# Kernel tuning notes

Measured on AMD Instinct MI355X. Metric: run time of the kernel, lower is better.

Reference implementation:

```python
import jax
import jax.numpy as jnp
from jax import lax

D_MODEL = 1024
BATCH = 2
SEQ = 8192
DEPTH = 2

GRID_W = 64
CTX_LEN = 256
N_MOD = 9
D_FF = ((8 * D_MODEL // 3 + 127) // 128) * 128
EPS = 1e-6

N_GROUPS = 4
GROUP_W = D_MODEL // N_GROUPS
MIX_W = N_GROUPS * GROUP_W

CONV_K = 31
LN_EPS = 1e-5
LRU_BLOCKS = 4
LRU_CONV_K = 4
LRU_C = 8.0
RWKV_HEAD = 64
RWKV_HEADS = GROUP_W // RWKV_HEAD
DECAY_LORA = 64
AAA_LORA = 64
GATE_LORA = 128
GN_EPS = 64e-5
QK_NOPE = 64
QK_ROPE = 32
V_HEAD = 64
MLA_HEADS = GROUP_W // V_HEAD
Q_LORA = 256
KV_LORA = 128
ROPE_BASE = 10000.0
Q_BLOCK = 128
SM_SCALE = (QK_NOPE + QK_ROPE) ** -0.5

A_COLS = 2 * GROUP_W
B_COLS = 2 * GROUP_W
C_COLS = 3 * GROUP_W + DECAY_LORA + AAA_LORA + GATE_LORA
D_COLS = Q_LORA + KV_LORA + QK_ROPE
IN_COLS = A_COLS + B_COLS + C_COLS + D_COLS
IN_SPLITS = (A_COLS, A_COLS + B_COLS, A_COLS + B_COLS + C_COLS)
RWKV_SPLITS = (GROUP_W, 2 * GROUP_W, 3 * GROUP_W, 3 * GROUP_W + DECAY_LORA,
               3 * GROUP_W + DECAY_LORA + AAA_LORA)


def rms_norm(x, gain=None):
    xf = x.astype(jnp.float32)
    y = xf * lax.rsqrt(jnp.mean(xf * xf, axis=-1, keepdims=True) + EPS)
    if gain is not None:
        y = y * gain.astype(jnp.float32)
    return y.astype(x.dtype)


def layer_norm(x, gain, bias):
    xf = x.astype(jnp.float32)
    mu = jnp.mean(xf, axis=-1, keepdims=True)
    var = jnp.mean(jnp.square(xf - mu), axis=-1, keepdims=True)
    y = (xf - mu) * lax.rsqrt(var + LN_EPS)
    return (y * gain.astype(jnp.float32) + bias.astype(jnp.float32)).astype(x.dtype)


def group_norm_heads(y, gain, bias):
    yf = y.astype(jnp.float32)
    mu = jnp.mean(yf, axis=-1, keepdims=True)
    var = jnp.mean(jnp.square(yf - mu), axis=-1, keepdims=True)
    yn = (yf - mu) * lax.rsqrt(var + GN_EPS)
    g = gain.astype(jnp.float32).reshape(RWKV_HEADS, RWKV_HEAD)
    b = bias.astype(jnp.float32).reshape(RWKV_HEADS, RWKV_HEAD)
    return (yn * g + b).astype(y.dtype)


def l2_normalize(t):
    tf = t.astype(jnp.float32)
    return (tf * lax.rsqrt(jnp.maximum(jnp.sum(tf * tf, axis=-1, keepdims=True), 1e-24))).astype(t.dtype)


def modulate(x, shift, scale):
    return rms_norm(x) * (1 + scale) + shift


def swiglu(h, w13, w2):
    gate, up = jnp.split(h @ w13, 2, axis=-1)
    return (jax.nn.silu(gate) * up) @ w2


def depthwise_conv(x, w, b, pad_left, pad_right):
    y = lax.conv_general_dilated(
        x, w[:, None, :].astype(x.dtype), window_strides=(1,),
        padding=((pad_left, pad_right),), dimension_numbers=('NWC', 'WIO', 'NWC'),
        feature_group_count=x.shape[-1])
    return y + b


def token_shift(u, mu_prev, mu_next):
    zero = jnp.zeros_like(u[:, :1])
    prev = jnp.concatenate([zero, u[:, :-1]], axis=1)
    nxt = jnp.concatenate([u[:, 1:], zero], axis=1)
    return u + mu_prev * (prev - u) + mu_next * (nxt - u)


def linear_scan(a, b, h0, reverse):
    def combine(e1, e2):
        a1, b1 = e1
        a2, b2 = e2
        return a1 * a2, a2 * b1 + b2
    a_cum, h = lax.associative_scan(combine, (a, b), reverse=reverse, axis=1)
    return h + a_cum * h0[:, None, :]


def wkv7_scan(r, decay, k, v, kk, b, s0, reverse):
    def step(s, inp):
        r_t, w_t, k_t, v_t, kk_t, b_t = inp
        sa = jnp.einsum('bhvk,bhk->bhv', s, kk_t)
        s = s * w_t[:, :, None, :] - sa[..., None] * b_t[:, :, None, :] + v_t[..., None] * k_t[:, :, None, :]
        return s, jnp.einsum('bhvk,bhk->bhv', s, r_t)
    xs = tuple(jnp.moveaxis(t, 1, 0) for t in (r, decay, k, v, kk, b))
    s_final, ys = lax.scan(step, s0, xs, reverse=reverse)
    return jnp.moveaxis(ys, 0, 1), s_final


def axial_rope_tables(t_len, dtype):
    t = jnp.arange(t_len, dtype=jnp.int32)
    rows = (t // GRID_W).astype(jnp.float32)
    cols = (t % GRID_W).astype(jnp.float32)
    n_freq = QK_ROPE // 4
    inv_freq = ROPE_BASE ** (-jnp.arange(n_freq, dtype=jnp.float32) / n_freq)
    ang = jnp.stack([rows[:, None] * inv_freq, cols[:, None] * inv_freq], axis=1)
    ang = jnp.concatenate([ang, ang], axis=-1).reshape(t_len, QK_ROPE)
    return jnp.cos(ang).astype(dtype), jnp.sin(ang).astype(dtype)


def apply_rope(x, cos, sin):
    xs = x.reshape(x.shape[:-1] + (2, 2, QK_ROPE // 4))
    rot = jnp.stack([-xs[..., 1, :], xs[..., 0, :]], axis=-2).reshape(x.shape)
    return x * cos + rot * sin


def conformer_conv(u, dw_w, dw_b, ln_g, ln_b):
    val, gate = jnp.split(u, 2, axis=-1)
    z = val * jax.nn.sigmoid(gate)
    z = depthwise_conv(z, dw_w, dw_b, CONV_K // 2, CONV_K // 2)
    return jax.nn.silu(layer_norm(z, ln_g, ln_b))


def rglru_mixer(u, uc, need_ctx_out, conv_w, conv_b, w_a, b_a, w_x, b_x, lam):
    pad_l = LRU_CONV_K // 2
    pad_r = LRU_CONV_K - 1 - pad_l

    def prepare(v):
        xb, gb = jnp.split(v, 2, axis=-1)
        return depthwise_conv(xb, conv_w, conv_b, pad_l, pad_r), gb

    def gates(xv, d):
        xh = xv.reshape(xv.shape[:-1] + (LRU_BLOCKS, GROUP_W // LRU_BLOCKS))
        r = jax.nn.sigmoid(jnp.einsum('bthi,hij->bthj', xh, w_a[d]).reshape(xv.shape) + b_a[d])
        i = jax.nn.sigmoid(jnp.einsum('bthi,hij->bthj', xh, w_x[d]).reshape(xv.shape) + b_x[d])
        log_a = -LRU_C * r * jax.nn.softplus(-lam[d])
        return jnp.exp(log_a), jnp.sqrt(-jnp.expm1(2 * log_a)) * (i * xv)

    xl, gl = prepare(u)
    xc, gc = prepare(uc)
    outs_l, outs_c = [], []
    for d, rev in ((0, False), (1, True)):
        a_c, b_c = gates(xc, d)
        h_c = linear_scan(a_c, b_c, jnp.zeros_like(xc[:, 0]), rev)
        h_final = h_c[:, 0] if rev else h_c[:, -1]
        a_l, b_l = gates(xl, d)
        outs_l.append(linear_scan(a_l, b_l, h_final, rev))
        outs_c.append(h_c)
    y_l = (outs_l[0] + outs_l[1]) * jax.nn.gelu(gl)
    y_c = (outs_c[0] + outs_c[1]) * jax.nn.gelu(gc) if need_ctx_out else None
    return y_l, y_c


def rwkv7_mixer(u, uc, need_ctx_out, mu_prev, mu_next, w0, w_up, a0, a_up, g_up,
                k_k, k_a, r_k, gn_g, gn_b):
    def heads(t):
        return t.reshape(t.shape[:-1] + (RWKV_HEADS, RWKV_HEAD))

    def prepare(v):
        v = token_shift(v, mu_prev, mu_next)
        r, k, val, wd, ad, gd = jnp.split(v, RWKV_SPLITS, axis=-1)
        return heads(r), k, heads(val), jnp.tanh(wd), ad, gd, l2_normalize(heads(k * k_k))

    def run(p, d, reverse, s0):
        r, k, v, wd, ad, _, kk = p
        decay = jnp.exp(-jnp.exp(-jax.nn.softplus(-(w0[d] + wd @ w_up[d])) - 0.5))
        a = jax.nn.sigmoid(a0[d] + ad @ a_up[d])
        k_d = heads(k * (1 + (a - 1) * k_a))
        y, s = wkv7_scan(r, heads(decay), k_d, v, kk, kk * heads(a), s0, reverse)
        bonus = jnp.sum(r * k_d * r_k, axis=-1, keepdims=True) * v
        return y, bonus, s

    def readout(p, ys, bonuses):
        g = jax.nn.sigmoid(p[5]) @ g_up
        o = group_norm_heads(ys[0] + ys[1], gn_g, gn_b) + bonuses[0] + bonuses[1]
        return o.reshape(o.shape[:-2] + (GROUP_W,)) * g

    p_l = prepare(u)
    p_c = prepare(uc)
    s0 = jnp.zeros((u.shape[0], RWKV_HEADS, RWKV_HEAD, RWKV_HEAD), u.dtype)
    ys_l, bs_l, ys_c, bs_c = [], [], [], []
    for d, rev in ((0, False), (1, True)):
        y_c, b_c, s_c = run(p_c, d, rev, s0)
        y_l, b_l, _ = run(p_l, d, rev, s_c)
        ys_l.append(y_l)
        bs_l.append(b_l)
        ys_c.append(y_c)
        bs_c.append(b_c)
    out_l = readout(p_l, ys_l, bs_l)
    out_c = readout(p_c, ys_c, bs_c) if need_ctx_out else None
    return out_l, out_c


def mla_mixer(u, uc, need_ctx_out, q_norm, w_uq, kv_norm, w_ukv, cos, sin):
    def queries(v):
        cq = v[..., :Q_LORA]
        return (rms_norm(cq, q_norm) @ w_uq).reshape(v.shape[:2] + (MLA_HEADS, QK_NOPE + QK_ROPE))

    def keys_values(v):
        ckv = v[..., Q_LORA:Q_LORA + KV_LORA]
        k_rope = v[..., Q_LORA + KV_LORA:]
        kv = (rms_norm(ckv, kv_norm) @ w_ukv).reshape(v.shape[:2] + (MLA_HEADS, QK_NOPE + V_HEAD))
        return kv[..., :QK_NOPE], kv[..., QK_NOPE:], k_rope

    def assemble_k(k_nope, k_rope):
        k_rope = jnp.broadcast_to(k_rope[:, :, None, :], k_nope.shape[:-1] + (QK_ROPE,))
        return jnp.concatenate([k_nope, k_rope], axis=-1)

    def attend(q, k, v):
        s = jnp.einsum('bqhd,bkhd->bhqk', q, k, preferred_element_type=jnp.float32) * SM_SCALE
        p = jax.nn.softmax(s, axis=-1).astype(v.dtype)
        return jnp.einsum('bhqk,bkhd->bqhd', p, v)

    q = queries(u)
    q = jnp.concatenate([q[..., :QK_NOPE],
                         apply_rope(q[..., QK_NOPE:], cos[:, None, :], sin[:, None, :])], axis=-1)
    k_nope, v, k_rope = keys_values(u)
    k = assemble_k(k_nope, apply_rope(k_rope, cos, sin))
    k_nope_c, v_c, k_rope_c = keys_values(uc)
    k_c = assemble_k(k_nope_c, k_rope_c)
    k_all = jnp.concatenate([k, k_c], axis=1)
    v_all = jnp.concatenate([v, v_c], axis=1)
    bsz, t_len = q.shape[0], q.shape[1]
    q_blocks = jnp.moveaxis(q.reshape(bsz, t_len // Q_BLOCK, Q_BLOCK, MLA_HEADS, QK_NOPE + QK_ROPE), 1, 0)
    o = lax.map(lambda qb: attend(qb, k_all, v_all), q_blocks)
    o = jnp.moveaxis(o, 0, 1).reshape(bsz, t_len, MLA_HEADS * V_HEAD)
    o_c = None
    if need_ctx_out:
        o_c = attend(queries(uc), k_c, v_c).reshape(bsz, uc.shape[1], MLA_HEADS * V_HEAD)
    return o, o_c


def setup_inputs(seed: int = 0) -> dict:
    key = jax.random.key(seed)
    keys = list(jax.random.split(key, 48))

    def nrm(shape, scale):
        return jax.random.normal(keys.pop(), shape, jnp.float32) * scale

# ... rest of the reference not shown
```

## Files before the change

### kernel.hip

```cpp
#include <hip/hip_runtime.h>
#include <hip/hip_cooperative_groups.h>
#include <cstdio>
#include <cstdint>
namespace cg = cooperative_groups;
namespace pg8 {
#define PG8_LAS __attribute__((address_space(3)))
typedef unsigned short bf16_t;
typedef short bf16x8 __attribute__((ext_vector_type(8)));
typedef float f32x4 __attribute__((ext_vector_type(4)));
typedef unsigned u32x4 __attribute__((ext_vector_type(4)));
constexpr int BM = 256, BK = 64, HALF = 128, HTB = HALF * BK * 2  , STAGE_BYTES = 8 * HTB, NXCD = 8, WGM = 8;

__host__ __device__ __forceinline__ int lds_byte(int r, int c) { const int st = (r >> 4) * 2 + (c >> 5), rr = r & 15, cc = c & 31, ob = rr * 64 + cc * 2; return st * 1024 + (ob ^ (((ob >> 9) & 1) << 5)); }
__host__ __device__ __forceinline__ void stage_rc(int b, int& R, int& C) { const int st = b / 1024, sb = b % 1024, swz = sb ^ (((sb >> 9) & 1) << 5); R = (st >> 1) * 16 + swz / 64; C = (st & 1) * 32 + (swz % 64) / 2; }
__host__ __device__ __forceinline__ int perm32(int rho) { const int n = rho >> 4, i = rho & 15; return 8 * (i >> 2) + 4 * n + (i & 3); }

struct Unit { int pm, pn; };
struct Gemm { const bf16_t* A; const bf16_t* Bt; int M, N, K; };

struct StaticOrder {
    int nM, nN, nwg, G, c;
    __host__ __device__ void init(int M, int N, int G_, int c_) { nM = M / BM; nN = N / BM; nwg = nM * nN; G = G_; c = c_; }
    __host__ __device__ bool next(int i, Unit& u) const {
        const long L = (long)i * G + c; if (L >= nwg) return false;
// ... 129 lines not shown
}

using pg8::f32x4; using pg8::bf16x8;
typedef unsigned short bf16;
typedef unsigned v4u __attribute__((ext_vector_type(4)));
typedef unsigned v2u __attribute__((ext_vector_type(2)));
typedef short s16x4 __attribute__((ext_vector_type(4)));

constexpr int DM = 1024, TLEN = 8192, CTXL = 256, TT = 8448, NLAT = 16384, NR = 16896, DFF = 2816, UC = 2560, NTILE = 528;
constexpr int NSEG = 64, SEGLEN = 132;
constexpr size_t MiB = 1u << 20;
constexpr size_t A8 = (size_t)NR * 256 * 2;
constexpr size_t OFF_MOD = 0, MOD_BYTES = 256 * 1024;
constexpr size_t OFF_XCTX = MiB / 4, OFF_XMY = 2 * MiB + MiB / 4, OFF_HU = 35 * MiB + MiB / 4, OFF_W = 126 * MiB, OFF_MIX = 167 * MiB, OFF_PR = 266 * MiB;
constexpr size_t W_13A = OFF_W, W_2A = OFF_W + 11 * MiB, W_13B = OFF_W + 16 * MiB + MiB / 2, W_2B = OFF_W + 27 * MiB + MiB / 2,
                 W_IN = OFF_W + 33 * MiB, W_OUT = OFF_W + 38 * MiB, W_UQ = OFF_W + 40 * MiB, W_UKV = OFF_W + 40 * MiB + 256 * 1024,
                 W_WUP = OFF_W + 40 * MiB + 384 * 1024, W_AUP = W_WUP + 65536, W_GUP = W_AUP + 65536, W_LWA = W_GUP + 65536, W_LWX = W_LWA + 65536;
constexpr size_t M_QB = OFF_MIX, M_KB = OFF_MIX + 12976128, M_VT = OFF_MIX + 25952256;
constexpr size_t M_LR0 = OFF_PR, M_LIX0 = OFF_PR + 2 * A8;
constexpr size_t M_SEGA = OFF_HU + 83 * MiB, M_SEGB = M_SEGA + MiB + MiB / 4, M_H0 = M_SEGB + MiB + MiB / 4;
constexpr size_t M_RR = OFF_MIX, M_KK = OFF_MIX + A8, M_VV = OFF_MIX + 2 * A8, M_WW = OFF_MIX + 3 * A8, M_BB = OFF_MIX + 7 * A8, M_KD = OFF_MIX + 9 * A8, M_GC = OFF_MIX + 11 * A8;
constexpr size_t M_YS = OFF_HU, M_PL = OFF_HU + 33 * MiB, M_SINIT = OFF_HU + 65 * MiB;
constexpr size_t M_PR = OFF_PR;
constexpr size_t WS_NEED = OFF_PR + 33 * MiB;
constexpr int LDS_BYTES = 131072 + 1024;
#ifndef REP_M1
#define REP_M1 1
#endif
#ifndef REP_M2
#define REP_M2 1
#endif
#ifndef REP_M3
#define REP_M3 1
#endif
#ifndef REP_SCAN
#define REP_SCAN 1
#endif
#ifndef REP_G1
#define REP_G1 1
#endif
constexpr float QSCALE = 0.10206207261596575f * 1.4426950408889634f;

struct Args { const float* in[40]; float* out; unsigned char* ws; };
typedef const __attribute__((address_space(4))) volatile unsigned long long kargq;
__device__ __forceinline__ const float* karg_in(int i) { kargq* p = (kargq*)__builtin_amdgcn_kernarg_segment_ptr(); return (const float*)p[i]; }
__device__ __forceinline__ float* karg_out() { kargq* p = (kargq*)__builtin_amdgcn_kernarg_segment_ptr(); return (float*)p[40]; }
__device__ __forceinline__ unsigned char* karg_ws() { kargq* p = (kargq*)__builtin_amdgcn_kernarg_segment_ptr(); return (unsigned char*)p[41]; }
#define IN(i) karg_in(i)
__device__ __forceinline__ int ltid() { int t = threadIdx.x; asm volatile("" : "+v"(t)); return t; }
__device__ __forceinline__ int lbid() { int t = blockIdx.x; asm volatile("" : "+s"(t)); return t; }
template <class T> __device__ __forceinline__ T* launder(T* p) { asm volatile("" : "+s"(p)); return p; }

__device__ __forceinline__ float bf2f(bf16 h) { return __uint_as_float((unsigned)h << 16); }
__device__ __forceinline__ unsigned f2bf(float f) { unsigned u = __float_as_uint(f); return (u + 0x7fffu + ((u >> 16) & 1u)) >> 16; }
__device__ __forceinline__ unsigned pk2(float lo, float hi) { return f2bf(lo) | (f2bf(hi) << 16); }
__device__ __forceinline__ float sigm(float x) { return __builtin_amdgcn_rcpf(1.f + __expf(-x)); }
__device__ __forceinline__ float siluf_(float x) { return x * __builtin_amdgcn_rcpf(1.f + __expf(-x)); }
__device__ __forceinline__ float tanhf_(float y) { return 1.f - 2.f * __builtin_amdgcn_rcpf(1.f + __expf(2.f * y)); }
__device__ __forceinline__ float geluf_(float x) { return 0.5f * x * (1.f + tanhf_(0.7978845608028654f * (x + 0.044715f * x * x * x))); }
template <int CTRL> __device__ __forceinline__ float dppf(float v) { return __int_as_float(__builtin_amdgcn_update_dpp(0, __float_as_int(v), CTRL, 0xF, 0xF, true)); }
__device__ __forceinline__ float rows4_max(float v) {
    auto a = __builtin_amdgcn_permlane16_swap(__float_as_uint(v), __float_as_uint(v), false, false); v = fmaxf(__uint_as_float(a[0]), __uint_as_float(a[1]));
    auto b = __builtin_amdgcn_permlane32_swap(__float_as_uint(v), __float_as_uint(v), false, false); return fmaxf(__uint_as_float(b[0]), __uint_as_float(b[1]));
}
__device__ __forceinline__ float rows4_sum(float v) {
    auto a = __builtin_amdgcn_permlane16_swap(__float_as_uint(v), __float_as_uint(v), false, false); v = __uint_as_float(a[0]) + __uint_as_float(a[1]);
    auto b = __builtin_amdgcn_permlane32_swap(__float_as_uint(v), __float_as_uint(v), false, false); return __uint_as_float(b[0]) + __uint_as_float(b[1]);
}
__device__ __forceinline__ float wave_sum(float v) {
    v += dppf<0xB1>(v); v += dppf<0x4E>(v); v += dppf<0x141>(v); v += dppf<0x140>(v);
    auto a = __builtin_amdgcn_permlane16_swap(__float_as_uint(v), __float_as_uint(v), false, false); v = __uint_as_float(a[0]) + __uint_as_float(a[1]);
    auto b = __builtin_amdgcn_permlane32_swap(__float_as_uint(v), __float_as_uint(v), false, false); return __uint_as_float(b[0]) + __uint_as_float(b[1]);
}
struct TileInfo { int b, isctx, t0, seqbase, seqlen; };
__device__ __forceinline__ TileInfo tile_info(int tile) {
    TileInfo ti;
    if (tile < 512) { ti.b = tile >> 8; ti.isctx = 0; ti.t0 = (tile & 255) * 32; ti.seqbase = ti.b * TLEN; ti.seqlen = TLEN; }
    else { const int q = tile - 512; ti.b = q >> 3; ti.isctx = 1; ti.t0 = (q & 7) * 32; ti.seqbase = NLAT + ti.b * CTXL; ti.seqlen = CTXL; }
    return ti;
}

struct EpiSwiglu {
    static constexpr bool PERM = true, AFTER_DRAIN = false;
    bf16* H;
    __device__ __forceinline__ void operator()(const f32x4 (&acc)[2][2][4][2], const pg8::Unit& u, int wr, int wc, int fr, int fq) const {
        int pm = u.pm, pn = u.pn; asm volatile("" : "+s"(pm), "+s"(pn), "+s"(wr), "+s"(wc), "+v"(fr), "+v"(fq));
        bf16* tb = H + (size_t)pm * 256 * DFF + pn * 128;
        const unsigned loff = (unsigned)((wr * 64 + fr) * DFF + wc * 32 + 8 * fq);
#pragma unroll
        for (int ai = 0; ai < 2; ++ai)
#pragma unroll
            for (int m = 0; m < 4; ++m) {
                bf16* rowp = tb + (loff + (unsigned)((ai * 128 + m * 16) * DFF));
                const f32x4 g0 = acc[ai][0][m][0], g1 = acc[ai][0][m][1], u0 = acc[ai][1][m][0], u1 = acc[ai][1][m][1];
                v4u w;
                w.x = pg8::cvt_pk_bf16(siluf_(g0[0]) * u0[0], siluf_(g0[1]) * u0[1]); w.y = pg8::cvt_pk_bf16(siluf_(g0[2]) * u0[2], siluf_(g0[3]) * u0[3]);
                w.z = pg8::cvt_pk_bf16(siluf_(g1[0]) * u1[0], siluf_(g1[1]) * u1[1]); w.w = pg8::cvt_pk_bf16(siluf_(g1[2]) * u1[2], siluf_(g1[3]) * u1[3]);
                *(v4u*)rowp = w;
            }
    }
};
struct EpiU {
    static constexpr bool PERM = true, AFTER_DRAIN = false;
    bf16* O; int ldc;
    __device__ __forceinline__ void operator()(const f32x4 (&acc)[2][2][4][2], const pg8::Unit& u, int wr, int wc, int fr, int fq) const {
        int pm = u.pm, pn = u.pn; asm volatile("" : "+s"(pm), "+s"(pn), "+s"(wr), "+s"(wc), "+v"(fr), "+v"(fq));
        bf16* tb = O + (size_t)pm * 256 * ldc + pn * 256;
        const unsigned loff = (unsigned)((wr * 64 + fr) * ldc + wc * 32 + 8 * fq);
// ... 152 lines not shown
            const int tid = ltid(); const int lane = tid & 63, wave = __builtin_amdgcn_readfirstlane(tid >> 6), ch = tid & 255, part = tid >> 8; (void)lane; (void)wave; (void)ch; (void)part;
            float* z = (float*)lds;
            float* cv = (float*)(lds + 65536);
            for (int tt = part; tt < 62; tt += 2) { const int t = ti.t0 - 15 + tt; float zz = 0.f;
                if (t >= 0 && t < ti.seqlen) { const bf16* ur = U + (size_t)(ti.seqbase + t) * UC; zz = bf2f(ur[ch]) * sigm(bf2f(ur[256 + ch])); }
                z[tt * 256 + ch] = zz; }
            __syncthreads();
            const float* dw = IN(12) + (size_t)l * 31 * 256 + ch;
            float acc[16]; const float bias = IN(13)[l * 256 + ch];
#pragma unroll
            for (int o = 0; o < 16; ++o) acc[o] = bias;
            for (int j = 0; j < 31; ++j) { const float w = dw[j * 256];
#pragma unroll
                for (int o = 0; o < 16; ++o) acc[o] += w * z[(part * 16 + o + j) * 256 + ch]; }
#pragma unroll
            for (int o = 0; o < 16; ++o) cv[(part * 16 + o) * 256 + ch] = acc[o];
            __syncthreads();
            const f32x4 lg = *(const f32x4*)(IN(14) + l * 256 + lane * 4), lb = *(const f32x4*)(IN(15) + l * 256 + lane * 4);
#pragma unroll
            for (int q = 0; q < 4; ++q) { const int t = wave * 4 + q; const f32x4 v = *(const f32x4*)(cv + t * 256 + lane * 4);
                const float mu = wave_sum((v[0] + v[1]) + (v[2] + v[3])) * (1.f / 256.f);
                const f32x4 dv = v - mu; const float var = wave_sum((dv[0] * dv[0] + dv[1] * dv[1]) + (dv[2] * dv[2] + dv[3] * dv[3])) * (1.f / 256.f);
                const f32x4 yn = dv * rsqrtf(var + 1e-5f) * lg + lb;
                v2u w; w.x = pk2(siluf_(yn[0]), siluf_(yn[1])); w.y = pk2(siluf_(yn[2]), siluf_(yn[3]));
                *(v2u*)(Y + (size_t)(row0 + t) * DM + lane * 4) = w; }
            __syncthreads();
        }
        if (mask & 2) {
            float* xvf = (float*)lds;
            bf16* xvb = (bf16*)(lds + 32768);
            bf16* rg = (bf16*)(lds + 49664);
            bf16* ixg = (bf16*)(lds + 82432);
            {
                const int tid = ltid(); const int ch = tid & 255, part = tid >> 8;
                const float* cw = IN(16) + (size_t)l * 4 * 256 + ch; const float w0 = cw[0], w1 = cw[256], w2 = cw[512], w3 = cw[768], cb = IN(17)[l * 256 + ch];
                float xin[19];
#pragma unroll
                for (int i = 0; i < 19; ++i) { const int t = ti.t0 + part * 16 + i - 2; xin[i] = (t >= 0 && t < ti.seqlen) ? bf2f(U[(size_t)(ti.seqbase + t) * UC + 512 + ch]) : 0.f; }
#pragma unroll
                for (int o = 0; o < 16; ++o) { const int tl = part * 16 + o;
                    const float v = cb + w0 * xin[o] + w1 * xin[o + 1] + w2 * xin[o + 2] + w3 * xin[o + 3];
                    xvf[tl * 256 + ch] = v; xvb[tl * 264 + ch] = (bf16)f2bf(v);
                }
            }
            __syncthreads();
            {
                const int tid = ltid(); const int ln = tid & 63, wv = __builtin_amdgcn_readfirstlane(tid >> 6), fr = ln & 15, fq = ln >> 4, blk = wv >> 1;
                const bf16* LWAt = (const bf16*)(ws + W_LWA); const bf16* LWXt = (const bf16*)(ws + W_LWX);
                bf16x8 af[2][2];
#pragma unroll
                for (int mt = 0; mt < 2; ++mt)
#pragma unroll
                    for (int ks = 0; ks < 2; ++ks) af[mt][ks] = *(const bf16x8*)(xvb + (mt * 16 + fr) * 264 + blk * 64 + ks * 32 + fq * 8);
#pragma unroll 1
                for (int dn = 0; dn < 4; ++dn) { const int d = dn >> 1, nt = wv * 2 + (dn & 1), ch = nt * 16 + fr, jj = (nt & 3) * 16 + fr;
                    f32x4 ca[2], cx[2];
#pragma unroll
                    for (int mt = 0; mt < 2; ++mt) { ca[mt] = (f32x4){0.f, 0.f, 0.f, 0.f}; cx[mt] = ca[mt]; }
#pragma unroll
                    for (int ks = 0; ks < 2; ++ks) { const size_t wo = ((size_t)(d * 4 + blk) * 64 + jj) * 64 + ks * 32 + fq * 8;
                        const bf16x8 ba = *(const bf16x8*)(LWAt + wo), bx = *(const bf16x8*)(LWXt + wo);
#pragma unroll
                        for (int mt = 0; mt < 2; ++mt) { ca[mt] = __builtin_amdgcn_mfma_f32_16x16x32_bf16(af[mt][ks], ba, ca[mt], 0, 0, 0); cx[mt] = __builtin_amdgcn_mfma_f32_16x16x32_bf16(af[mt][ks], bx, cx[mt], 0, 0, 0); } }
                    const float bga = IN(19)[(l * 2 + d) * 256 + ch], bgx = IN(21)[(l * 2 + d) * 256 + ch];
                    bf16* LR = (bf16*)(ws + M_LR0 + (size_t)d * A8); bf16* LIX = (bf16*)(ws + M_LIX0 + (size_t)d * A8);
#pragma unroll
                    for (int mt = 0; mt < 2; ++mt)
#pragma unroll
                        for (int j = 0; j < 4; ++j) { const int t = mt * 16 + fq * 4 + j;
                            const bf16 rb = (bf16)f2bf(sigm(ca[mt][j] + bga)), ib = (bf16)f2bf(sigm(cx[mt][j] + bgx) * xvf[t * 256 + ch]);
                            LR[(size_t)(row0 + t) * 256 + ch] = rb; LIX[(size_t)(row0 + t) * 256 + ch] = ib;
                            rg[(d * 32 + t) * 256 + ch] = rb; ixg[(d * 32 + t) * 256 + ch] = ib; }
                }
            }
            __syncthreads();
            {
                const int tid = ltid(); const int ch = tid & 255, d = tid >> 8;
                const float lam = IN(22)[(l * 2 + d) * 256 + ch];
                const float cch = -8.f * log1pf(__expf(-lam));
                float A = 1.f, B = 0.f;
#pragma unroll 8
                for (int tt = 0; tt < 32; ++tt) { const int t = d ? 31 - tt : tt;
                    const float al = __expf(cch * bf2f(rg[(d * 32 + t) * 256 + ch])); const float bb = sqrtf(fmaxf(1.f - al * al, 0.f)) * bf2f(ixg[(d * 32 + t) * 256 + ch]); B = al * B + bb; A *= al; }
                ((float*)(ws + M_SEGA))[(size_t)(tile * 2 + d) * 256 + ch] = A;
                ((float*)(ws + M_SEGB))[(size_t)(tile * 2 + d) * 256 + ch] = B;
            }
            __syncthreads();
        }
        if (mask & 4) {
            const int tid = ltid(); const int lane = tid & 63, wave = __builtin_amdgcn_readfirstlane(tid >> 6), ch = tid & 255, part = tid >> 8; (void)lane; (void)wave; (void)ch; (void)part;
            bf16* As = (bf16*)lds;
            float* kr = (float*)(lds + 32768);
            float* rs = (float*)(lds + 32768 + 4096);
            for (int idx = tid; idx < 32 * 52; idx += 512) { const int t = idx / 52, cc = idx % 52;
                const v4u v = *(const v4u*)(U + (size_t)(row0 + t) * UC + 2048 + cc * 8);
                if (cc < 48) *(v4u*)(As + t * 392 + cc * 8) = v;
                else { const int c0 = (cc - 48) * 8; float* kp = kr + t * 32 + c0;
                    kp[0] = __uint_as_float(v.x << 16); kp[1] = __uint_as_float(v.x & 0xffff0000u); kp[2] = __uint_as_float(v.y << 16); kp[3] = __uint_as_float(v.y & 0xffff0000u);
                    kp[4] = __uint_as_float(v.z << 16); kp[5] = __uint_as_float(v.z & 0xffff0000u); kp[6] = __uint_as_float(v.w << 16); kp[7] = __uint_as_float(v.w & 0xffff0000u); } }
            __syncthreads();
#pragma unroll
            for (int q = 0; q < 4; ++q) { const int t = wave * 4 + q; float sq = 0.f, sk = 0.f;
#pragma unroll
                for (int j = 0; j < 4; ++j) { const float v = bf2f(As[t * 392 + lane + 64 * j]); sq += v * v; }
#pragma unroll
                for (int j = 0; j < 2; ++j) { const float v = bf2f(As[t * 392 + 256 + lane + 64 * j]); sk += v * v; }
                sq = wave_sum(sq); sk = wave_sum(sk);
                if (lane == 0) { rs[t * 2] = rsqrtf(sq * (1.f / 256.f) + 1e-6f); rs[t * 2 + 1] = rsqrtf(sk * (1.f / 128.f) + 1e-6f); } }
            __syncthreads();
            const int fr = lane & 15, fq = lane >> 4;
            bf16* QB = (bf16*)(ws + M_QB); bf16* KB = (bf16*)(ws + M_KB); bf16* VT = (bf16*)(ws + M_VT);
            const bf16* WUQ = (const bf16*)(ws + W_UQ); const bf16* WUKV = (const bf16*)(ws + W_UKV);
            const int keybase = ti.isctx ? TLEN : 0;
#pragma unroll 1
            for (int i = 0; i < 3; ++i) { const int nt = wave * 3 + i;
                f32x4 c0 = {0.f, 0.f, 0.f, 0.f}, c1 = c0;
#pragma unroll
                for (int ks = 0; ks < 8; ++ks) { const bf16x8 bfr = *(const bf16x8*)(WUQ + (size_t)(nt * 16 + fr) * 256 + ks * 32 + fq * 8);
                    const bf16x8 a0 = *(const bf16x8*)(As + fr * 392 + ks * 32 + fq * 8), a1 = *(const bf16x8*)(As + (16 + fr) * 392 + ks * 32 + fq * 8);
                    c0 = __builtin_amdgcn_mfma_f32_16x16x32_bf16(a0, bfr, c0, 0, 0, 0); c1 = __builtin_amdgcn_mfma_f32_16x16x32_bf16(a1, bfr, c1, 0, 0, 0); }
                const int hq = nt / 6, wt = nt % 6, dd = wt * 16 + fr;
#pragma unroll
                for (int mt = 0; mt < 2; ++mt)
#pragma unroll
                    for (int j = 0; j < 4; ++j) { const int tl = mt * 16 + fq * 4 + j; const int t = ti.t0 + tl;
                        float v = (mt ? c1[j] : c0[j]) * rs[tl * 2];
                        const float pv = dppf<0x128>(v);
                        if (wt >= 4 && !ti.isctx) { const int f = fr & 7; const float pos = (wt == 4) ? (float)(t >> 6) : (float)(t & 63);
                            const float ang = pos * __expf(-(float)f * (9.210340371976184f / 8.f)); float sn, cs; __sincosf(ang, &sn, &cs);
                            v = (fr & 8) ? (v * cs + pv * sn) : (v * cs - pv * sn); }
                        QB[((size_t)(ti.b * 4 + hq) * TT + keybase + t) * 96 + dd] = (bf16)f2bf(v * QSCALE); } }
#pragma unroll 1
            for (int i = 0; i < 4; ++i) { const int nt = wave * 4 + i;
                f32x4 c0 = {0.f, 0.f, 0.f, 0.f}, c1 = c0;
#pragma unroll
                for (int ks = 0; ks < 4; ++ks) { const bf16x8 bfr = *(const bf16x8*)(WUKV + (size_t)(nt * 16 + fr) * 128 + ks * 32 + fq * 8);
                    const bf16x8 a0 = *(const bf16x8*)(As + fr * 392 + 256 + ks * 32 + fq * 8), a1 = *(const bf16x8*)(As + (16 + fr) * 392 + 256 + ks * 32 + fq * 8);
                    c0 = __builtin_amdgcn_mfma_f32_16x16x32_bf16(a0, bfr, c0, 0, 0, 0); c1 = __builtin_amdgcn_mfma_f32_16x16x32_bf16(a1, bfr, c1, 0, 0, 0); }
                const int hk = nt >> 3, wt = nt & 7;
#pragma unroll
                for (int mt = 0; mt < 2; ++mt)
#pragma unroll
                    for (int j = 0; j < 4; ++j) { const int tl = mt * 16 + fq * 4 + j; const int key = keybase + ti.t0 + tl;
                        const float v = (mt ? c1[j] : c0[j]) * rs[tl * 2 + 1];
                        if (wt < 4) KB[((size_t)(ti.b * 4 + hk) * TT + key) * 96 + wt * 16 + fr] = (bf16)f2bf(v);
                        else VT[((size_t)(ti.b * 4 + hk) * 64 + (wt - 4) * 16 + fr) * TT + key] = (bf16)f2bf(v); } }
            { const int tl = tid >> 4, p = tid & 15, ax = p >> 3, f = p & 7; const int t = ti.t0 + tl;
                float x0 = kr[tl * 32 + ax * 16 + f], x1 = kr[tl * 32 + ax * 16 + 8 + f];
                if (!ti.isctx) { const float pos = ax == 0 ? (float)(t >> 6) : (float)(t & 63); const float ang = pos * __expf(-(float)f * (9.210340371976184f / 8.f));
                    float sn, cs; __sincosf(ang, &sn, &cs); const float y0 = x0 * cs - x1 * sn, y1 = x1 * cs + x0 * sn; x0 = y0; x1 = y1; }
                const bf16 b0 = (bf16)f2bf(x0), b1 = (bf16)f2bf(x1);
#pragma unroll
                for (int h = 0; h < 4; ++h) { bf16* kp = KB + ((size_t)(ti.b * 4 + h) * TT + keybase + t) * 96 + 64 + ax * 16 + f; kp[0] = b0; kp[8] = b1; } }
            __syncthreads();
        }
    }
}

__device__ __forceinline__ void attn_unit(unsigned char* lds, const bf16* QB, const bf16* KB, const bf16* VT, bf16* Y, int b, int h, int q0, int key_lo, int nkt, int tid) {
    const int lane = tid & 63, wave = tid >> 6, fr = lane & 15, fq = lane >> 4;
    const int bh = b * 4 + h;
    constexpr int KSTR = 104, VSTR = 72, KBUF = 64 * KSTR, VBUF = 64 * VSTR;
    bf16* Ks = (bf16*)lds;
    bf16* Vs = (bf16*)lds + 2 * KBUF;
    const int qw = q0 + wave * 32;
    bf16x8 qf[2][3];
#pragma unroll
    for (int qt = 0; qt < 2; ++qt)
#pragma unroll
        for (int ks = 0; ks < 3; ++ks) qf[qt][ks] = *(const bf16x8*)(QB + ((size_t)bh * TT + qw + qt * 16 + fr) * 96 + ks * 32 + fq * 8);
    float mrun[2] = {-1e30f, -1e30f}, lrun[2] = {0.f, 0.f};
    f32x4 o[4][2];
#pragma unroll
    for (int dt = 0; dt < 4; ++dt)
#pragma unroll
        for (int qt = 0; qt < 2; ++qt) o[dt][qt] = (f32x4){0.f, 0.f, 0.f, 0.f};
    const v4u* kg = (const v4u*)(KB + ((size_t)bh * TT + key_lo) * 96);
    const bf16* vg = VT + ((size_t)bh * 64 + (tid >> 3)) * TT + key_lo + (tid & 7) * 8;
    const int kc0 = tid, kc1 = 512 + tid;
    const int ko0 = (kc0 / 12) * KSTR + (kc0 % 12) * 8, ko1 = (kc1 / 12) * KSTR + (kc1 % 12) * 8, vo = (tid >> 3) * VSTR + (tid & 7) * 8;
    v4u rk0, rk1 = {0u, 0u, 0u, 0u}, rv;
    rk0 = kg[kc0]; if (tid < 256) rk1 = kg[kc1]; rv = *(const v4u*)vg;
    *(v4u*)(Ks + ko0) = rk0; if (tid < 256) *(v4u*)(Ks + ko1) = rk1; *(v4u*)(Vs + vo) = rv;
    __syncthreads();
    for (int kt = 0; kt < nkt; ++kt) {
        const int cur = kt & 1;
        if (kt + 1 < nkt) { const v4u* kn = kg + (size_t)(kt + 1) * 768; rk0 = kn[kc0]; if (tid < 256) rk1 = kn[kc1]; rv = *(const v4u*)(vg + (kt + 1) * 64); }
        const bf16* kb = Ks + cur * KBUF; const bf16* vb = Vs + cur * VBUF;
        f32x4 st[4][2];
#pragma unroll
        for (int k4 = 0; k4 < 4; ++k4) {
            st[k4][0] = (f32x4){0.f, 0.f, 0.f, 0.f}; st[k4][1] = st[k4][0];
#pragma unroll
            for (int ks = 0; ks < 3; ++ks) { const bf16x8 kf = *(const bf16x8*)(kb + (k4 * 16 + fr) * KSTR + ks * 32 + fq * 8);
                st[k4][0] = __builtin_amdgcn_mfma_f32_16x16x32_bf16(kf, qf[0][ks], st[k4][0], 0, 0, 0);
                st[k4][1] = __builtin_amdgcn_mfma_f32_16x16x32_bf16(kf, qf[1][ks], st[k4][1], 0, 0, 0); }
        }
        bf16x8 pb[2][2];
#pragma unroll
// ... 118 lines not shown
        const TileInfo ti = tile_info(tile);
        const int row0 = tile * 32;
        if (mask & 1) lru_rescan(a, l, lds, tile, ltid());
        if (mask & 6) {
        {
            const int tid2 = ltid(); const int chunk = tid2 & 127, tg8 = tid2 >> 7, c0 = chunk * 8;
            const bf16* ub = U + (size_t)row0 * UC + 1024 + c0;
            v4u rw[10];
#pragma unroll
            for (int q = 0; q < 10; ++q) { const int tl = tg8 * 8 + q - 1; const int t = ti.t0 + tl;
                rw[q] = (t >= 0 && t < ti.seqlen) ? *(const v4u*)(ub + (ptrdiff_t)tl * UC) : (v4u){0u, 0u, 0u, 0u}; }
            const f32x4 mp0 = *(const f32x4*)(mup + c0), mp1 = *(const f32x4*)(mup + c0 + 4), mn0 = *(const f32x4*)(mun + c0), mn1 = *(const f32x4*)(mun + c0 + 4);
            const float mp[8] = {mp0[0], mp0[1], mp0[2], mp0[3], mp1[0], mp1[1], mp1[2], mp1[3]}, mn[8] = {mn0[0], mn0[1], mn0[2], mn0[3], mn1[0], mn1[1], mn1[2], mn1[3]};
#pragma unroll
            for (int q = 0; q < 8; ++q) { const int tl = tg8 * 8 + q; float ts[8];
#pragma unroll
                for (int e = 0; e < 8; ++e) { const unsigned wm = rw[q][e >> 1], w0 = rw[q + 1][e >> 1], wn = rw[q + 2][e >> 1];
                    const float um = (e & 1) ? __uint_as_float(wm & 0xffff0000u) : __uint_as_float(wm << 16);
                    const float u0 = (e & 1) ? __uint_as_float(w0 & 0xffff0000u) : __uint_as_float(w0 << 16);
                    const float un = (e & 1) ? __uint_as_float(wn & 0xffff0000u) : __uint_as_float(wn << 16);
                    ts[e] = u0 + mp[e] * (um - u0) + mn[e] * (un - u0); }
                if (chunk >= 32 && chunk < 64) { float* kp = kl + tl * 256 + (c0 - 256); *(f32x4*)kp = (f32x4){ts[0], ts[1], ts[2], ts[3]}; *(f32x4*)(kp + 4) = (f32x4){ts[4], ts[5], ts[6], ts[7]}; }
                else {
                    if (chunk >= 96 && chunk < 104) {
#pragma unroll
                        for (int e = 0; e < 8; ++e) ts[e] = tanhf_(ts[e]); }
                    if (chunk >= 112) {
#pragma unroll
                        for (int e = 0; e < 8; ++e) ts[e] = sigm(ts[e]); }
                    v4u o; o.x = pk2(ts[0], ts[1]); o.y = pk2(ts[2], ts[3]); o.z = pk2(ts[4], ts[5]); o.w = pk2(ts[6], ts[7]);
                    if (chunk < 32) *(v4u*)(RR + (size_t)(row0 + tl) * 256 + c0) = o;
                    else if (chunk < 96) *(v4u*)(VV + (size_t)(row0 + tl) * 256 + (c0 - 512)) = o;
                    else if (chunk < 104) *(v4u*)(twb + tl * 72 + (c0 - 768)) = o;
                    else if (chunk < 112) *(v4u*)(tab + tl * 72 + (c0 - 832)) = o;
                    else *(v4u*)(tgb + tl * 136 + (c0 - 896)) = o; }
            }
        }
        __syncthreads();
        {
            const int tid2 = ltid(); const int ch = tid2 & 255, pt = tid2 >> 8; const float kkc = IN(30)[l * 256 + ch];
#pragma unroll 4
            for (int q = 0; q < 16; ++q) { const int t = pt * 16 + q; const float kr = kl[t * 256 + ch] * kkc; const float nrm = wave_sum(kr * kr);
                const float kk = kr * rsqrtf(fmaxf(nrm, 1e-24f)); kkn[t * 256 + ch] = kk; KKo[(size_t)(row0 + t) * 256 + ch] = (bf16)f2bf(kk); }
        }
        __syncthreads();
        {
            const int tid2 = ltid(); const int ln = tid2 & 63, wv = __builtin_amdgcn_readfirstlane(tid2 >> 6), fr = ln & 15, fq = ln >> 4;
            const bf16* WUPt = (const bf16*)(ws + W_WUP); const bf16* AUPt = (const bf16*)(ws + W_AUP); const bf16* GUPt = (const bf16*)(ws + W_GUP);
            bf16x8 aw[2][2], aa[2][2];
#pragma unroll
            for (int mt = 0; mt < 2; ++mt)
#pragma unroll
                for (int ks = 0; ks < 2; ++ks) { aw[mt][ks] = *(const bf16x8*)(twb + (mt * 16 + fr) * 72 + ks * 32 + fq * 8); aa[mt][ks] = *(const bf16x8*)(tab + (mt * 16 + fr) * 72 + ks * 32 + fq * 8); }
#pragma unroll 1
            for (int dn = 0; dn < 4; ++dn) { const int d = dn >> 1, nt = wv * 2 + (dn & 1), ch = nt * 16 + fr;
                if (!((mask >> (1 + d)) & 1)) continue;
                f32x4 cw[2], ca[2];
#pragma unroll
                for (int mt = 0; mt < 2; ++mt) { cw[mt] = (f32x4){0.f, 0.f, 0.f, 0.f}; ca[mt] = cw[mt]; }
#pragma unroll
                for (int ks = 0; ks < 2; ++ks) { const bf16x8 bw = *(const bf16x8*)(WUPt + ((size_t)d * 256 + ch) * 64 + ks * 32 + fq * 8), ba = *(const bf16x8*)(AUPt + ((size_t)d * 256 + ch) * 64 + ks * 32 + fq * 8);
#pragma unroll
                    for (int mt = 0; mt < 2; ++mt) { cw[mt] = __builtin_amdgcn_mfma_f32_16x16x32_bf16(aw[mt][ks], bw, cw[mt], 0, 0, 0); ca[mt] = __builtin_amdgcn_mfma_f32_16x16x32_bf16(aa[mt][ks], ba, ca[mt], 0, 0, 0); } }
                const float w0 = IN(25)[(l * 2 + d) * 256 + ch], a0 = IN(27)[(l * 2 + d) * 256 + ch], kac = IN(31)[l * 256 + ch];
                float* WW = (float*)(ws + M_WW) + (size_t)d * NR * 256; bf16* BB = (bf16*)(ws + M_BB + (size_t)d * A8); bf16* KD = (bf16*)(ws + M_KD + (size_t)d * A8);
#pragma unroll
                for (int mt = 0; mt < 2; ++mt)
#pragma unroll
                    for (int j = 0; j < 4; ++j) { const int t = mt * 16 + fq * 4 + j; const size_t o = (size_t)(row0 + t) * 256 + ch;
                        const float e = sigm(w0 + cw[mt][j]) * 0.6065306597126334f;
                        const float av = sigm(a0 + ca[mt][j]);
                        WW[o] = __expf(-e);
                        KD[o] = (bf16)f2bf(kl[t * 256 + ch] * (1.f + (av - 1.f) * kac));
                        BB[o] = (bf16)f2bf(kkn[t * 256 + ch] * av); }
            }
#pragma unroll 1
            for (int nl = 0; nl < 2; ++nl) { const int ch = (wv * 2 + nl) * 16 + fr;
                if (!(mask & 4)) continue;
                f32x4 cg[2] = {(f32x4){0.f, 0.f, 0.f, 0.f}, (f32x4){0.f, 0.f, 0.f, 0.f}};
#pragma unroll
                for (int ks = 0; ks < 4; ++ks) { const bf16x8 bg = *(const bf16x8*)(GUPt + (size_t)ch * 128 + ks * 32 + fq * 8);
#pragma unroll
                    for (int mt = 0; mt < 2; ++mt) { const bf16x8 ag = *(const bf16x8*)(tgb + (mt * 16 + fr) * 136 + ks * 32 + fq * 8); cg[mt] = __builtin_amdgcn_mfma_f32_16x16x32_bf16(ag, bg, cg[mt], 0, 0, 0); } }
#pragma unroll
                for (int mt = 0; mt < 2; ++mt)
#pragma unroll
                    for (int j = 0; j < 4; ++j) GC[(size_t)(row0 + mt * 16 + fq * 4 + j) * 256 + ch] = (bf16)f2bf(cg[mt][j]);
            }
        }
        __syncthreads();
        }
    }
}

typedef const unsigned cu32;
typedef const float cf32;
__device__ __forceinline__ int chain_row(int b, int d, int tau) {
    return tau < CTXL ? (NLAT + b * CTXL + (d ? CTXL - 1 - tau : tau)) : (b * TLEN + (d ? TLEN - 1 - (tau - CTXL) : (tau - CTXL)));
}
template <int MODE>
__device__ __forceinline__ void rwkv_steps(float (&S)[64], int b, int h, int d, int tau0, int n, unsigned char* ws, int lane, float* wl) {
    const bf16* KKp = (const bf16*)(ws + M_KK); const bf16* RRp = (const bf16*)(ws + M_RR); const bf16* VVp = (const bf16*)(ws + M_VV);
    const float* WWp = (const float*)(ws + M_WW) + (size_t)d * NR * 256; const bf16* BBp = (const bf16*)(ws + M_BB + (size_t)d * A8); const bf16* KDp = (const bf16*)(ws + M_KD + (size_t)d * A8);
    float* YS = (float*)(ws + M_YS) + (size_t)d * NR * 256;
    float pk, pw, pb, pkd = 0.f, pr = 0.f, pv = 0.f; size_t poff;
#define RWKV_LOAD(s_) do { poff = (size_t)chain_row(b, d, tau0 + (s_)) * 256 + h * 64 + lane; pk = bf2f(KKp[poff]); pw = WWp[poff]; pb = bf2f(BBp[poff]); \
        if (MODE != 1) { pkd = bf2f(KDp[poff]); pv = bf2f(VVp[poff]); } if (MODE == 2) pr = bf2f(RRp[poff]); } while (0)
    RWKV_LOAD(0);
    for (int s = 0; s < n; ++s) {
        float* buf = wl + (s & 1) * 320;
        buf[lane] = pk; buf[64 + lane] = pw; buf[128 + lane] = pb;
        if (MODE != 1) buf[192 + lane] = pkd;
        if (MODE == 2) buf[256 + lane] = pr;
        const float vv = pv; const size_t yoff = poff;
        if (s + 1 < n) RWKV_LOAD(s + 1);
        float sa0 = 0.f, sa1 = 0.f, sa2 = 0.f, sa3 = 0.f;
#pragma unroll
        for (int i = 0; i < 64; i += 4) { const f32x4 k4 = *(const f32x4*)(buf + i);
            sa0 += S[i] * k4[0]; sa1 += S[i + 1] * k4[1]; sa2 += S[i + 2] * k4[2]; sa3 += S[i + 3] * k4[3]; }
        const float nsa = -((sa0 + sa1) + (sa2 + sa3));
        float y0 = 0.f, y1 = 0.f, y2 = 0.f, y3 = 0.f;
#pragma unroll
        for (int i = 0; i < 64; i += 4) { const f32x4 w4 = *(const f32x4*)(buf + 64 + i), b4 = *(const f32x4*)(buf + 128 + i);
            f32x4 t = nsa * b4;
            if (MODE != 1) { const f32x4 kd4 = *(const f32x4*)(buf + 192 + i); t += vv * kd4; }
            S[i] = S[i] * w4[0] + t[0]; S[i + 1] = S[i + 1] * w4[1] + t[1]; S[i + 2] = S[i + 2] * w4[2] + t[2]; S[i + 3] = S[i + 3] * w4[3] + t[3];
            if (MODE == 2) { const f32x4 r4 = *(const f32x4*)(buf + 256 + i); y0 += S[i] * r4[0]; y1 += S[i + 1] * r4[1]; y2 += S[i + 2] * r4[2]; y3 += S[i + 3] * r4[3]; } }
        if (MODE == 2) YS[yoff] = (y0 + y1) + (y2 + y3);
    }
// ... 102 lines not shown
        for (int i = 0; i < 16; i += 2) { *(f32x4*)(o + 2 * i) = (f32x4){SL[i].x, SL[i].y, SL[i + 1].x, SL[i + 1].y}; *(f32x4*)(o + 4096 + 2 * i) = (f32x4){SI[i].x, SI[i].y, SI[i + 1].x, SI[i + 1].y}; }
        __syncthreads();
    }
}
__device__ __forceinline__ void phase_m5(const Args& a, unsigned char* lds, int G, int bid, int tid) {
    unsigned char* ws = karg_ws(); const float* PL = (const float*)(ws + M_PL); float* SI = (float*)(ws + M_SINIT);
    float* Sx = (float*)lds;
    const int lane = tid & 63, wv = __builtin_amdgcn_readfirstlane(tid >> 6), fr = lane & 15, fq = lane >> 4;
    const bool act = wv < 4;
    for (int u = bid; u < 64; u += G) {
        const int chain = u >> 2, row0 = (u & 3) * 16, col = (wv & 3) * 16 + fr;
        const float* Pg = PL + ((size_t)(chain * NSEG) * 2 + 1) * 4096; const float* Lg = PL + ((size_t)(chain * NSEG) * 2) * 4096;
        float* SIc = SI + (size_t)(chain * NSEG) * 4096;
        f32x4 cur = {0.f, 0.f, 0.f, 0.f}; f32x4 lv[3]; float pb[3][16];
#pragma unroll
        for (int q = 0; q < 3; ++q) { lv[q] = cur;
            if (act) { const float* Pn = Pg + (size_t)q * 8192; const float* Ln = Lg + (size_t)q * 8192;
#pragma unroll
                for (int ks = 0; ks < 16; ++ks) pb[q][ks] = Pn[(4 * ks + fq) * 64 + col];
#pragma unroll
                for (int j = 0; j < 4; ++j) lv[q][j] = Ln[(row0 + fq * 4 + j) * 64 + col]; } }
        for (int g0 = 0; g0 < NSEG - 1; g0 += 3) {
#pragma unroll
            for (int q = 0; q < 3; ++q) { const int g = g0 + q;
                if (act) {
#pragma unroll
                    for (int j = 0; j < 4; ++j) { SIc[(size_t)g * 4096 + (row0 + fq * 4 + j) * 64 + col] = cur[j]; Sx[(fq * 4 + j) * 68 + col] = cur[j]; }
                }
                __syncthreads();
                if (act) {
                    f32x4 acc = lv[q];
#pragma unroll
                    for (int ks = 0; ks < 16; ++ks) { const float av = Sx[fr * 68 + 4 * ks + fq]; acc = __builtin_amdgcn_mfma_f32_16x16x4f32(av, pb[q][ks], acc, 0, 0, 0); }
                    cur = acc;
                    if (g + 3 < NSEG - 1) { const float* Pn = Pg + (size_t)(g + 3) * 8192; const float* Ln = Lg + (size_t)(g + 3) * 8192;
#pragma unroll
                        for (int ks = 0; ks < 16; ++ks) pb[q][ks] = Pn[(4 * ks + fq) * 64 + col];
#pragma unroll
                        for (int j = 0; j < 4; ++j) lv[q][j] = Ln[(row0 + fq * 4 + j) * 64 + col]; }
                }
                __syncthreads();
            }
        }
        if (act) {
#pragma unroll
            for (int j = 0; j < 4; ++j) SIc[(size_t)(NSEG - 1) * 4096 + (row0 + fq * 4 + j) * 64 + col] = cur[j];
        }
    }
}
__device__ __forceinline__ void phase_m6(const Args& a, unsigned char* lds, int G, int bid, int tid) {
    const int lane = tid & 63, wave = __builtin_amdgcn_readfirstlane(tid >> 6);
    unsigned char* ws = karg_ws(); const float* SI = (const float*)(ws + M_SINIT);
    float* wl = (float*)lds + wave * 256;
    for (int task = bid * 8 + wave; task < 16 * (NSEG - 1); task += G * 8) {
        const int seg = 1 + task % (NSEG - 1), chain = task / (NSEG - 1);
        const int d = chain & 1, h = (chain >> 1) & 3, b = chain >> 3;
        float* YS = (float*)(ws + M_YS) + (size_t)d * NR * 256; const float* PR = (const float*)(ws + M_PR) + (size_t)d * NR * 256;
        f32x2 S0[32];
        const float* si = SI + ((size_t)(chain * NSEG + seg) * 64 + lane) * 64;
#pragma unroll
        for (int i = 0; i < 32; i += 2) { const f32x4 v = *(const f32x4*)(si + 2 * i); S0[i] = v.lo; S0[i + 1] = v.hi; }
        const int tau0 = seg * SEGLEN;
        size_t o[4]; float p[4], y[4];
#pragma unroll
        for (int k = 0; k < 4; ++k) { o[k] = (size_t)chain_row(b, d, tau0 + k) * 256 + h * 64 + lane; p[k] = PR[o[k]]; y[k] = YS[o[k]]; }
        for (int s = 0; s < SEGLEN; s += 4) {
            size_t c[4]; float yy[4];
#pragma unroll
            for (int k = 0; k < 4; ++k) { wl[k * 64 + lane] = p[k]; c[k] = o[k]; yy[k] = y[k]; }
            if (s + 4 < SEGLEN) {
#pragma unroll
                for (int k = 0; k < 4; ++k) { o[k] = (size_t)chain_row(b, d, tau0 + s + 4 + k) * 256 + h * 64 + lane; p[k] = PR[o[k]]; y[k] = YS[o[k]]; } }
#pragma unroll
            for (int k = 0; k < 4; k += 2) {
                f32x2 a0 = {0.f, 0.f}, a1 = a0, b0 = a0, b1 = a0;
#pragma unroll
                for (int q = 0; q < 16; ++q) { const f32x4 u = *(const f32x4*)(wl + k * 64 + 4 * q), w = *(const f32x4*)(wl + (k + 1) * 64 + 4 * q);
                    a0 += S0[2 * q] * u.lo; a1 += S0[2 * q + 1] * u.hi; b0 += S0[2 * q] * w.lo; b1 += S0[2 * q + 1] * w.hi; }
                const f32x2 ta = a0 + a1, tb = b0 + b1;
                yy[k] += ta.x + ta.y; yy[k + 1] += tb.x + tb.y;
            }
#pragma unroll
            for (int k = 0; k < 4; ++k) YS[c[k]] = yy[k];
            asm volatile("" ::: "memory");
        }
    }
}
__device__ __forceinline__ void phase_m7(const Args& a, int l, int gw, int NGW, int lane) {
    unsigned char* ws = karg_ws();
    const float* Y0 = (const float*)(ws + M_YS); const float* Y1 = Y0 + (size_t)NR * 256;
    const bf16* RR = (const bf16*)(ws + M_RR); const bf16* VV = (const bf16*)(ws + M_VV); const bf16* KD0 = (const bf16*)(ws + M_KD); const bf16* KD1 = (const bf16*)(ws + M_KD + A8);
    const bf16* GC = (const bf16*)(ws + M_GC); bf16* Y = (bf16*)(ws + OFF_XMY);
    for (int r = gw; r < NR; r += NGW) {
#pragma unroll
        for (int h = 0; h < 4; ++h) { const int c = h * 64 + lane; const size_t o = (size_t)r * 256 + c;
            const float ys = Y0[o] + Y1[o];
            const float mu = wave_sum(ys) * (1.f / 64.f); const float dv = ys - mu; const float var = wave_sum(dv * dv) * (1.f / 64.f);
            float ov = dv * rsqrtf(var + 64e-5f) * IN(33)[l * 256 + c] + IN(34)[l * 256 + c];
            const float rv = bf2f(RR[o]), rk = IN(32)[l * 256 + c], vv = bf2f(VV[o]);
            const float b0 = wave_sum(rv * bf2f(KD0[o]) * rk), b1 = wave_sum(rv * bf2f(KD1[o]) * rk);
            ov += (b0 + b1) * vv;
            Y[(size_t)r * DM + 512 + c] = (bf16)f2bf(ov * bf2f(GC[o])); }
    }
}

#define LAS __attribute__((address_space(3)))
#define XB_TMO      128
// ... 187 lines not shown
```

Measured before the change: 3.723 ms.

## Use hardware bf16 conversion, unroll projection loops, pack VT stores, remap m6 tasks

```diff
diff --git a/kernel.hip b/kernel.hip
--- a/kernel.hip
+++ b/kernel.hip
@@ -205,8 +205,9 @@
 template <class T> __device__ __forceinline__ T* launder(T* p) { asm volatile("" : "+s"(p)); return p; }
 
 __device__ __forceinline__ float bf2f(bf16 h) { return __uint_as_float((unsigned)h << 16); }
-__device__ __forceinline__ unsigned f2bf(float f) { unsigned u = __float_as_uint(f); return (u + 0x7fffu + ((u >> 16) & 1u)) >> 16; }
-__device__ __forceinline__ unsigned pk2(float lo, float hi) { return f2bf(lo) | (f2bf(hi) << 16); }
+typedef float cvf32x2 __attribute__((ext_vector_type(2))); typedef __bf16 cvbf16x2 __attribute__((ext_vector_type(2)));
+__device__ __forceinline__ unsigned pk2(float lo, float hi) { cvf32x2 v = {lo, hi}; cvbf16x2 b = __builtin_convertvector(v, cvbf16x2); return __builtin_bit_cast(unsigned, b); }
+__device__ __forceinline__ unsigned f2bf(float f) { return pk2(f, 0.f) & 0xffffu; }
 __device__ __forceinline__ float sigm(float x) { return __builtin_amdgcn_rcpf(1.f + __expf(-x)); }
 __device__ __forceinline__ float siluf_(float x) { return x * __builtin_amdgcn_rcpf(1.f + __expf(-x)); }
 __device__ __forceinline__ float tanhf_(float y) { return 1.f - 2.f * __builtin_amdgcn_rcpf(1.f + __expf(2.f * y)); }
@@ -465,7 +466,7 @@
                 for (int mt = 0; mt < 2; ++mt)
 #pragma unroll
                     for (int ks = 0; ks < 2; ++ks) af[mt][ks] = *(const bf16x8*)(xvb + (mt * 16 + fr) * 264 + blk * 64 + ks * 32 + fq * 8);
-#pragma unroll 1
+#pragma unroll
                 for (int dn = 0; dn < 4; ++dn) { const int d = dn >> 1, nt = wv * 2 + (dn & 1), ch = nt * 16 + fr, jj = (nt & 3) * 16 + fr;
                     f32x4 ca[2], cx[2];
 #pragma unroll
@@ -525,7 +526,7 @@
             bf16* QB = (bf16*)(ws + M_QB); bf16* KB = (bf16*)(ws + M_KB); bf16* VT = (bf16*)(ws + M_VT);
             const bf16* WUQ = (const bf16*)(ws + W_UQ); const bf16* WUKV = (const bf16*)(ws + W_UKV);
             const int keybase = ti.isctx ? TLEN : 0;
-#pragma unroll 1
+#pragma unroll
             for (int i = 0; i < 3; ++i) { const int nt = wave * 3 + i;
                 f32x4 c0 = {0.f, 0.f, 0.f, 0.f}, c1 = c0;
 #pragma unroll
@@ -543,7 +544,7 @@
                             const float ang = pos * __expf(-(float)f * (9.210340371976184f / 8.f)); float sn, cs; __sincosf(ang, &sn, &cs);
                             v = (fr & 8) ? (v * cs + pv * sn) : (v * cs - pv * sn); }
                         QB[((size_t)(ti.b * 4 + hq) * TT + keybase + t) * 96 + dd] = (bf16)f2bf(v * QSCALE); } }
-#pragma unroll 1
+#pragma unroll
             for (int i = 0; i < 4; ++i) { const int nt = wave * 4 + i;
                 f32x4 c0 = {0.f, 0.f, 0.f, 0.f}, c1 = c0;
 #pragma unroll
@@ -552,12 +553,15 @@
                     c0 = __builtin_amdgcn_mfma_f32_16x16x32_bf16(a0, bfr, c0, 0, 0, 0); c1 = __builtin_amdgcn_mfma_f32_16x16x32_bf16(a1, bfr, c1, 0, 0, 0); }
                 const int hk = nt >> 3, wt = nt & 7;
 #pragma unroll
-                for (int mt = 0; mt < 2; ++mt)
-#pragma unroll
-                    for (int j = 0; j < 4; ++j) { const int tl = mt * 16 + fq * 4 + j; const int key = keybase + ti.t0 + tl;
-                        const float v = (mt ? c1[j] : c0[j]) * rs[tl * 2 + 1];
-                        if (wt < 4) KB[((size_t)(ti.b * 4 + hk) * TT + key) * 96 + wt * 16 + fr] = (bf16)f2bf(v);
-                        else VT[((size_t)(ti.b * 4 + hk) * 64 + (wt - 4) * 16 + fr) * TT + key] = (bf16)f2bf(v); } }
+                for (int mt = 0; mt < 2; ++mt) { float vv[4];
+#pragma unroll
+                    for (int j = 0; j < 4; ++j) { const int tl = mt * 16 + fq * 4 + j; vv[j] = (mt ? c1[j] : c0[j]) * rs[tl * 2 + 1]; }
+                    const int key0 = keybase + ti.t0 + mt * 16 + fq * 4;
+                    if (wt < 4) {
+#pragma unroll
+                        for (int j = 0; j < 4; ++j) KB[((size_t)(ti.b * 4 + hk) * TT + key0 + j) * 96 + wt * 16 + fr] = (bf16)f2bf(vv[j]); }
+                    else { v2u w; w.x = pk2(vv[0], vv[1]); w.y = pk2(vv[2], vv[3]);
+                        *(v2u*)(VT + ((size_t)(ti.b * 4 + hk) * 64 + (wt - 4) * 16 + fr) * TT + key0) = w; } } }
             { const int tl = tid >> 4, p = tid & 15, ax = p >> 3, f = p & 7; const int t = ti.t0 + tl;
                 float x0 = kr[tl * 32 + ax * 16 + f], x1 = kr[tl * 32 + ax * 16 + 8 + f];
                 if (!ti.isctx) { const float pos = ax == 0 ? (float)(t >> 6) : (float)(t & 63); const float ang = pos * __expf(-(float)f * (9.210340371976184f / 8.f));
@@ -782,7 +786,7 @@
             for (int mt = 0; mt < 2; ++mt)
 #pragma unroll
                 for (int ks = 0; ks < 2; ++ks) { aw[mt][ks] = *(const bf16x8*)(twb + (mt * 16 + fr) * 72 + ks * 32 + fq * 8); aa[mt][ks] = *(const bf16x8*)(tab + (mt * 16 + fr) * 72 + ks * 32 + fq * 8); }
-#pragma unroll 1
+#pragma unroll
             for (int dn = 0; dn < 4; ++dn) { const int d = dn >> 1, nt = wv * 2 + (dn & 1), ch = nt * 16 + fr;
                 if (!((mask >> (1 + d)) & 1)) continue;
                 f32x4 cw[2], ca[2];
@@ -804,7 +808,7 @@
                         KD[o] = (bf16)f2bf(kl[t * 256 + ch] * (1.f + (av - 1.f) * kac));
                         BB[o] = (bf16)f2bf(kkn[t * 256 + ch] * av); }
             }
-#pragma unroll 1
+#pragma unroll
             for (int nl = 0; nl < 2; ++nl) { const int ch = (wv * 2 + nl) * 16 + fr;
                 if (!(mask & 4)) continue;
                 f32x4 cg[2] = {(f32x4){0.f, 0.f, 0.f, 0.f}, (f32x4){0.f, 0.f, 0.f, 0.f}};
@@ -1013,7 +1017,7 @@
     const int lane = tid & 63, wave = __builtin_amdgcn_readfirstlane(tid >> 6);
     unsigned char* ws = karg_ws(); const float* SI = (const float*)(ws + M_SINIT);
     float* wl = (float*)lds + wave * 256;
-    for (int task = bid * 8 + wave; task < 16 * (NSEG - 1); task += G * 8) {
+    for (int task = wave * G + bid; task < 16 * (NSEG - 1); task += G * 8) {
         const int seg = 1 + task % (NSEG - 1), chain = task / (NSEG - 1);
         const int d = chain & 1, h = (chain >> 1) & 3, b = chain >> 3;
         float* YS = (float*)(ws + M_YS) + (size_t)d * NR * 256; const float* PR = (const float*)(ws + M_PR) + (size_t)d * NR * 256;
```

Result: faster. 3.640 ms (-2.2%).
